# Kernel optimization log

Measured on AMD Instinct MI355X. Metric: run time of the kernel, lower is better.

Reference implementation:

```python
import functools
import jax, jax.numpy as jnp
from jax import lax

D_MODEL = 2048
BATCH = 4
SEQ = 2048
DEPTH = 1
DEC_BATCH = 32
DEC_SEQ = 1
PAST_LEN = 16384

MIX_WIDTH = D_MODEL
ATTN_WIDTH = MIX_WIDTH // 2
GMLP_WIDTH = MIX_WIDTH - ATTN_WIDTH
HEAD_DIM = 64
N_HEADS = ATTN_WIDTH // HEAD_DIM
N_KV_HEADS = 4
GQA_GROUP = N_HEADS // N_KV_HEADS
KV_WIDTH = N_KV_HEADS * HEAD_DIM
WINDOW = 128
ROPE_THETA = 500000.0
ROPE_DIM = HEAD_DIM // 4
CHUNK = 128
GMLP_GROUP_DIM = 128
N_GMLP_GROUPS = GMLP_WIDTH // GMLP_GROUP_DIM
D_FF = ((8 * D_MODEL // 3 + 127) // 128) * 128
N_SUB = 3
ALPHA = (2.0 * DEPTH) ** 0.25
BETA = (8.0 * DEPTH) ** -0.25
LN_EPS = 1e-5
Q_END = ATTN_WIDTH
K_END = Q_END + KV_WIDTH
V_END = K_END + KV_WIDTH
U_END = V_END + GMLP_WIDTH
IN_WIDTH = U_END + GMLP_WIDTH


def layer_norm(x, g, b):
    xf = x.astype(jnp.float32)
    mu = xf.mean(-1, keepdims=True)
    var = jnp.square(xf - mu).mean(-1, keepdims=True)
    return ((xf - mu) * lax.rsqrt(var + LN_EPS) * g + b).astype(x.dtype)


def rms_norm(x, g):
    xf = x.astype(jnp.float32)
    return (xf * lax.rsqrt(jnp.square(xf).mean(-1, keepdims=True) + LN_EPS) * g).astype(x.dtype)


def partial_rope(x, pos):
    half = ROPE_DIM // 2
    inv = ROPE_THETA ** (-(jnp.arange(half, dtype=jnp.float32) * 2.0) / ROPE_DIM)
    ang = pos.astype(jnp.float32)[:, None] * inv[None, :]
    cos = jnp.cos(ang)[None, :, None, :]
    sin = jnp.sin(ang)[None, :, None, :]
    xr = x[..., :ROPE_DIM].astype(jnp.float32)
    x1, x2 = xr[..., :half], xr[..., half:]
    rot = jnp.concatenate([x1 * cos - x2 * sin, x2 * cos + x1 * sin], -1).astype(x.dtype)
    return jnp.concatenate([rot, x[..., ROPE_DIM:]], -1)


def sink_attention(q, k, v, mask, sinks):
    s = jnp.einsum('...qkgd,...ckd->...kgqc', q.astype(jnp.float32), k.astype(jnp.float32)) * (HEAD_DIM ** -0.5)
    s = jnp.where(mask, s, -jnp.inf)
    sink = sinks.astype(jnp.float32).reshape(N_KV_HEADS, GQA_GROUP, 1, 1)
    m = jnp.maximum(s.max(-1, keepdims=True), sink)
    p = jnp.exp(s - m)
    w = p / (p.sum(-1, keepdims=True) + jnp.exp(sink - m))
    return jnp.einsum('...kgqc,...ckd->...qkgd', w.astype(v.dtype), v)


def spatial_mix(vn, w_s, b_s):
    t = vn.shape[-3]
    w = jnp.where(jnp.tril(jnp.ones((t, t), dtype=bool)), w_s[:, :t, :t], 0.0).astype(vn.dtype)
    mix = jnp.einsum('gij,...jgd->...igd', w, vn)
    return mix + b_s[:, :t].T[:, :, None].astype(vn.dtype)


def gmlp_branch(pu, pv, gn_g, gn_b, w_s, b_s):
    u = jax.nn.gelu(pu)
    v = jax.nn.gelu(pv)
    grp = v.shape[:-1] + (N_GMLP_GROUPS, GMLP_GROUP_DIM)
    vn = layer_norm(v.reshape(grp), gn_g.reshape(N_GMLP_GROUPS, GMLP_GROUP_DIM), gn_b.reshape(N_GMLP_GROUPS, GMLP_GROUP_DIM))
    gated = u.reshape(grp) * spatial_mix(vn, w_s, b_s)
    return gated.reshape(u.shape), vn.reshape(v.shape)


def split_projection(p):
    return p[..., :Q_END], p[..., Q_END:K_END], p[..., K_END:V_END], p[..., V_END:U_END], p[..., U_END:IN_WIDTH]


def mix_output(attn, gm, out_g, w_o):
    merged = jnp.concatenate([rms_norm(attn, out_g[:ATTN_WIDTH]), rms_norm(gm, out_g[ATTN_WIDTH:])], -1)
    return merged @ w_o


def mixer_prompt(h, w_in, sinks, gn_g, gn_b, w_s, b_s, out_g, w_o):
    b, s, _ = h.shape
    q, k, v, pu, pv = split_projection(h @ w_in)
    pos = jnp.arange(s)
    q = partial_rope(q.reshape(b, s, N_HEADS, HEAD_DIM), pos)
    k = partial_rope(k.reshape(b, s, N_KV_HEADS, HEAD_DIM), pos)
    v = v.reshape(b, s, N_KV_HEADS, HEAD_DIM)
    nb = s // WINDOW
    qb = q.reshape(b, nb, WINDOW, N_KV_HEADS, GQA_GROUP, HEAD_DIM)

    def band_keys(t):
        prev = jnp.concatenate([jnp.zeros_like(t[:, :WINDOW]), t[:, :-WINDOW]], 1)
        return jnp.concatenate([prev.reshape(b, nb, WINDOW, N_KV_HEADS, HEAD_DIM),
                                t.reshape(b, nb, WINDOW, N_KV_HEADS, HEAD_DIM)], 2)

    kb, vb = band_keys(k), band_keys(v)
    qi = jnp.arange(WINDOW)[:, None]
    ci = jnp.arange(2 * WINDOW)[None, :]
    rel = WINDOW + qi - ci
    band = (rel >= 0) & (rel < WINDOW)
    valid = band[None] & ((jnp.arange(nb)[:, None, None] > 0) | (ci >= WINDOW)[None])
    attn = sink_attention(qb, kb, vb, valid[:, None, None], sinks).reshape(b, s, ATTN_WIDTH)
    nc = s // CHUNK
    gm, _ = gmlp_branch(pu.reshape(b, nc, CHUNK, GMLP_WIDTH), pv.reshape(b, nc, CHUNK, GMLP_WIDTH), gn_g, gn_b, w_s, b_s)
    gm = gm.reshape(b, s, GMLP_WIDTH)
    buf = min(WINDOW, s)
    return mix_output(attn, gm, out_g, w_o), (k[:, s - buf:], v[:, s - buf:])


def mixer_sample(h, cache_k, cache_v, w_in, sinks, gn_g, gn_b, w_s, b_s, out_g, w_o):
    b, t, _ = h.shape
    buf = cache_k.shape[1]
    q, k, v, pu, pv = split_projection(h @ w_in)
    pos = PAST_LEN + jnp.arange(t)
    q = partial_rope(q.reshape(b, t, N_HEADS, HEAD_DIM), pos)
    k = partial_rope(k.reshape(b, t, N_KV_HEADS, HEAD_DIM), pos)
    v = v.reshape(b, t, N_KV_HEADS, HEAD_DIM)
    k_all = jnp.concatenate([cache_k.astype(k.dtype), k], 1)
    v_all = jnp.concatenate([cache_v.astype(v.dtype), v], 1)
    kpos = PAST_LEN - buf + jnp.arange(buf + t)
    rel = pos[:, None] - kpos[None, :]
    mask = (rel >= 0) & (rel < WINDOW)
    attn = sink_attention(q.reshape(b, t, N_KV_HEADS, GQA_GROUP, HEAD_DIM), k_all, v_all, mask[None, None], sinks)
    attn = attn.reshape(b, t, ATTN_WIDTH)
    gm, vn = gmlp_branch(pu, pv, gn_g, gn_b, w_s, b_s)
    return mix_output(attn, gm, out_g, w_o), (k_all[:, t:], v_all[:, t:], vn)


def swiglu(h, w_up, w_down):
    up = h @ w_up
    return (jax.nn.silu(up[..., D_FF:]) * up[..., :D_FF]) @ w_down


def run_layer(x, c, mixer, w_ada, b_ada, ln_g, ln_b, w_up, w_down):
    mod = (jax.nn.silu(c) @ w_ada + b_ada).reshape(c.shape[0], N_SUB, 3, D_MODEL)
    shift, scale, gate = mod[:, :, 0, None], mod[:, :, 1, None], mod[:, :, 2, None]

    def modulate(t, i):
        return t * (1.0 + scale[:, i]) + shift[:, i]

    x = layer_norm(ALPHA * x + 0.5 * gate[:, 0] * swiglu(modulate(x, 0), w_up[0], w_down[0]), ln_g[0], ln_b[0])
    mixed, states = mixer(modulate(x, 1))
    x = layer_norm(ALPHA * x + gate[:, 1] * mixed, ln_g[1], ln_b[1])
    x = layer_norm(ALPHA * x + 0.5 * gate[:, 2] * swiglu(modulate(x, 2), w_up[1], w_down[1]), ln_g[2], ln_b[2])
    return x, states


def setup_inputs(seed: int = 0) -> dict:
    key = jax.random.key(seed)
    ks = jax.random.split(key, 22)
    buf = min(WINDOW, PAST_LEN)

    def nrm(k, shape, scale=1.0):
        return scale * jax.random.normal(k, shape, jnp.float32)

    return {
        "x_prompt": nrm(ks[0], (BATCH, SEQ, D_MODEL)),
        "x_sample": nrm(ks[1], (DEC_BATCH, DEC_SEQ, D_MODEL)),
        "cache_k_win": nrm(ks[2], (DEPTH, DEC_BATCH, buf, N_KV_HEADS, HEAD_DIM)),
        "cache_v_win": nrm(ks[3], (DEPTH, DEC_BATCH, buf, N_KV_HEADS, HEAD_DIM)),
        "c_prompt": nrm(ks[4], (BATCH, D_MODEL)),
        "c_sample": nrm(ks[5], (DEC_BATCH, D_MODEL)),
        "w_ada": nrm(ks[6], (DEPTH, D_MODEL, N_SUB * 3 * D_MODEL), 0.5 * D_MODEL ** -0.5),
        "b_ada": nrm(ks[7], (DEPTH, N_SUB * 3 * D_MODEL), 0.02),
        "ln_g": 1.0 + nrm(ks[8], (DEPTH, N_SUB, D_MODEL), 0.02),
        "ln_b": nrm(ks[9], (DEPTH, N_SUB, D_MODEL), 0.02),
        "w_ffn_up": nrm(ks[10], (DEPTH, 2, D_MODEL, 2 * D_FF), D_MODEL ** -0.5),
        "w_ffn_down": nrm(ks[11], (DEPTH, 2, D_FF, D_MODEL), BETA * D_FF ** -0.5),
        "w_in": nrm(ks[12], (DEPTH, D_MODEL, IN_WIDTH), D_MODEL ** -0.5),
        "attn_sinks": nrm(ks[13], (DEPTH, N_HEADS), 0.5),
        "gmlp_norm_g": 1.0 + nrm(ks[14], (DEPTH, GMLP_WIDTH), 0.02),
        "gmlp_norm_b": nrm(ks[15], (DEPTH, GMLP_WIDTH), 0.02),
        "w_spatial": nrm(ks[16], (DEPTH, N_GMLP_GROUPS, CHUNK, CHUNK), CHUNK ** -0.5),
        "b_spatial": 1.0 + nrm(ks[17], (DEPTH, N_GMLP_GROUPS, CHUNK), 0.02),
        "out_norm_g": 1.0 + nrm(ks[18], (DEPTH, MIX_WIDTH), 0.02),
        "w_o": nrm(ks[19], (DEPTH, MIX_WIDTH, D_MODEL), BETA * MIX_WIDTH ** -0.5),
    }


def reference(x_prompt, x_sample, cache_k_win, cache_v_win, c_prompt, c_sample, w_ada, b_ada, ln_g, ln_b,
              w_ffn_up, w_ffn_down, w_in, attn_sinks, gmlp_norm_g, gmlp_norm_b, w_spatial, b_spatial,
              out_norm_g, w_o):
    yp, ys = x_prompt, x_sample
    kp, vp, kss, vss, gvs = [], [], [], [], []
    for l in range(DEPTH):
        mix_w = (w_in[l], attn_sinks[l], gmlp_norm_g[l], gmlp_norm_b[l], w_spatial[l], b_spatial[l], out_norm_g[l], w_o[l])
        common = (w_ada[l], b_ada[l], ln_g[l], ln_b[l], w_ffn_up[l], w_ffn_down[l])
        yp, (k_new, v_new) = run_layer(yp, c_prompt, functools.partial(mixer_prompt, w_in=mix_w[0], sinks=mix_w[1], gn_g=mix_w[2], gn_b=mix_w[3], w_s=mix_w[4], b_s=mix_w[5], out_g=mix_w[6], w_o=mix_w[7]), *common)
        ys, (k_s, v_s, gv_s) = run_layer(ys, c_sample, functools.partial(mixer_sample, cache_k=cache_k_win[l], cache_v=cache_v_win[l], w_in=mix_w[0], sinks=mix_w[1], gn_g=mix_w[2], gn_b=mix_w[3], w_s=mix_w[4], b_s=mix_w[5], out_g=mix_w[6], w_o=mix_w[7]), *common)
        kp.append(k_new)
        vp.append(v_new)
        kss.append(k_s)
        vss.append(v_s)
        gvs.append(gv_s)
    return (yp, ys, jnp.stack(kp), jnp.stack(vp), jnp.stack(kss), jnp.stack(vss), jnp.stack(gvs))
```

## Files before the change

### kernel.hip

```cpp
#include <hip/hip_runtime.h>
#include <hip/hip_cooperative_groups.h>
#include <cstdio>
#include <cstdint>
namespace cg = cooperative_groups;
#ifndef DUP_P0
#define DUP_P0 0
#endif
#ifndef DUP_UP
#define DUP_UP 0
#endif
#ifndef DUP_DN
#define DUP_DN 0
#endif
#ifndef DUP_MIX
#define DUP_MIX 0
#endif
#ifndef DUP_IN
#define DUP_IN 0
#endif
#ifndef DUP_WO
#define DUP_WO 0
#endif
#ifndef DUP_ROW
#define DUP_ROW 0
// ... 74 lines not shown
            for (int m = 0; m < 4; ++m)
#pragma unroll
                for (int n = 0; n < 2; ++n) acc[a][b][m][n] = (f32x4){0.f, 0.f, 0.f, 0.f};
    bf16x8 At[4][2], B0[2][2], B1[2][2];
    const char* cA = (const char*)g.A + (size_t)cur.pm * tstep; const char* cB = (const char*)g.Bt + (size_t)cur.pn * tstep;
    S.a_ready(cur);
    if constexpr (SP2) {
        PG8_STAGE(PG8_SB(0, 0), cB, voffB); PG8_STAGE(PG8_SB(0, 1), cB + hstep, voffB); PG8_STAGE(PG8_SA(0, 0), cA, voffA); PG8_STAGE(PG8_SA(0, 1), cA + hstep, voffA);
        if (wr == 1) PG8_BAR;
        PG8_WAIT_V(2); PG8_BAR;
        PG8_STAGE(PG8_SB(1, 0), cB + kstep, voffB); PG8_STAGE(PG8_SA(1, 0), cA + kstep, voffA); PG8_STAGE(PG8_SB(1, 1), cB + hstep + kstep, voffB);
        PG8_WAIT_V(6); PG8_BAR;
    } else {
        PG8_STAGE(PG8_SB(0, 0), cB, voffB); PG8_STAGE(PG8_SA(0, 0), cA, voffA); PG8_STAGE(PG8_SB(0, 1), cB + hstep, voffB); PG8_STAGE(PG8_SA(0, 1), cA + hstep, voffA);
        if (wr == 1) PG8_BAR;
        PG8_WAIT_V(4); PG8_BAR;
        PG8_STAGE(PG8_SB(1, 0), cB + kstep, voffB); PG8_STAGE(PG8_SA(1, 0), cA + kstep, voffA); PG8_STAGE(PG8_SB(1, 1), cB + hstep + kstep, voffB);
        PG8_WAIT_V(6); PG8_BAR;
    }
    for (;;) {
        const bool has_next = S.next(ui + 1, nxt);
        const char* nA = has_next ? (const char*)g.A + (size_t)nxt.pm * tstep : cA; const char* nB = has_next ? (const char*)g.Bt + (size_t)nxt.pn * tstep : cB;
        for (int t = 0; t < nt; t += 2) {
            const bool last = (t == nt - 2);
            const char* a1 = cA + (size_t)(t + 1) * kstep;
            const char* a2 = last ? nA : cA + (size_t)(t + 2) * kstep; const char* b2 = last ? nB : cB + (size_t)(t + 2) * kstep;
            const char* a3 = a2 + kstep; const char* b3 = b2 + kstep;
            if (last && has_next) S.a_ready(nxt);
            if constexpr (SP2) {
            PG8_LDB(B0, 0, 0); PG8_LDB(B1, 0, 1); PG8_SCHED; PG8_LDA(At, 0, 0); PG8_STAGE(PG8_SA(1, 1), a1 + hstep, voffA);
            PG8_WAIT_V(8); PG8_WAIT_L(0); PG8_BAR; PG8_MMA(0, 0, At, B0); PG8_MMA(0, 1, At, B1); PG8_BAR; PG8_SCHED;
            PG8_LDA(At, 0, 1); PG8_STAGE(PG8_SB(0, 0), b2, voffB); PG8_STAGE(PG8_SB(0, 1), b2 + hstep, voffB); PG8_STAGE(PG8_SA(0, 0), a2, voffA);
            PG8_WAIT_V(8); PG8_WAIT_L(0); PG8_BAR; PG8_MMA(1, 0, At, B0); PG8_MMA(1, 1, At, B1); PG8_BAR; PG8_SCHED;
            PG8_LDB(B0, 1, 0); PG8_LDB(B1, 1, 1); PG8_SCHED; PG8_LDA(At, 1, 0); PG8_STAGE(PG8_SA(0, 1), a2 + hstep, voffA);
            PG8_WAIT_V(8); PG8_WAIT_L(0); PG8_BAR; PG8_MMA(0, 0, At, B0); PG8_MMA(0, 1, At, B1); PG8_BAR; PG8_SCHED;
            PG8_LDA(At, 1, 1); PG8_STAGE(PG8_SB(1, 0), b3, voffB); PG8_STAGE(PG8_SB(1, 1), b3 + hstep, voffB); PG8_STAGE(PG8_SA(1, 0), a3, voffA);
            PG8_WAIT_V(8); PG8_WAIT_L(0); PG8_BAR; PG8_MMA(1, 0, At, B0); PG8_MMA(1, 1, At, B1); PG8_BAR; PG8_SCHED;
            } else {
            PG8_LDB(B0, 0, 0); PG8_SCHED; PG8_LDA(At, 0, 0); PG8_STAGE(PG8_SA(1, 1), a1 + hstep, voffA);
            PG8_WAIT_L(8); PG8_BAR; PG8_WAIT_L(0); PG8_MMA(0, 0, At, B0); PG8_BAR; PG8_SCHED;
            PG8_LDB(B1, 0, 1); PG8_STAGE(PG8_SB(0, 0), b2, voffB);
            PG8_BAR; PG8_WAIT_L(0); PG8_MMA(0, 1, At, B1); PG8_BAR;
            PG8_LDA(At, 0, 1); PG8_STAGE(PG8_SA(0, 0), a2, voffA);
            PG8_BAR; PG8_WAIT_L(0); PG8_MMA(1, 0, At, B0); PG8_BAR; PG8_SCHED;
            PG8_STAGE(PG8_SB(0, 1), b2 + hstep, voffB);
            PG8_WAIT_V(6); PG8_BAR; PG8_MMA(1, 1, At, B1); PG8_BAR;
            PG8_LDB(B0, 1, 0); PG8_SCHED; PG8_LDA(At, 1, 0); PG8_STAGE(PG8_SA(0, 1), a2 + hstep, voffA);
            PG8_WAIT_L(8); PG8_BAR; PG8_WAIT_L(0); PG8_MMA(0, 0, At, B0); PG8_BAR; PG8_SCHED;
            PG8_LDB(B1, 1, 1); PG8_STAGE(PG8_SB(1, 0), b3, voffB);
            PG8_BAR; PG8_WAIT_L(0); PG8_MMA(0, 1, At, B1); PG8_BAR;
            PG8_LDA(At, 1, 1); PG8_STAGE(PG8_SA(1, 0), a3, voffA);
            PG8_BAR; PG8_WAIT_L(0); PG8_MMA(1, 0, At, B0); PG8_BAR; PG8_SCHED;
            PG8_STAGE(PG8_SB(1, 1), b3 + hstep, voffB);
            PG8_WAIT_V(6); PG8_BAR; PG8_MMA(1, 1, At, B1); PG8_BAR;
            }
        }
        if constexpr (FP8) asm volatile("s_nop 15\n\ts_nop 15\n\ts_nop 15\n\ts_nop 15" ::: "memory");
        if constexpr (ALIGN_EPI) { if (wr == 0) PG8_BAR; }
        if constexpr (!Epi::AFTER_DRAIN) { E(acc, cur, wr, wc, fr, fq); S.done(cur); }
        if (!has_next) break;
#pragma unroll
        for (int a = 0; a < 2; ++a)
#pragma unroll
            for (int b = 0; b < 2; ++b)
#pragma unroll
                for (int m = 0; m < 4; ++m)
#pragma unroll
                    for (int n = 0; n < 2; ++n) acc[a][b][m][n] = (f32x4){0.f, 0.f, 0.f, 0.f};
        cur = nxt; cA = nA; cB = nB; ++ui;
        if constexpr (ALIGN_EPI) { if (wr == 1) PG8_BAR; }
    }
    PG8_WAIT_V(0);
    if constexpr (!ALIGN_EPI) { if (wr == 0) PG8_BAR; }
    PG8_BAR;
    if constexpr (Epi::AFTER_DRAIN) { E.fused(acc, cur, wr, wc, fr, fq, lds, wid, lane); S.done(cur); }
#undef PG8_SA
#undef PG8_SB
#undef PG8_STAGE
#undef PG8_LDA
#undef PG8_LDB
#undef PG8_MMA
#undef PG8_WAIT_V
#undef PG8_WAIT_L
#undef PG8_BAR
#undef PG8_SCHED
}
}
#define LAS __attribute__((address_space(3)))
typedef unsigned short bf16_t;
typedef short bf16x8 __attribute__((ext_vector_type(8)));
typedef float f32x4 __attribute__((ext_vector_type(4)));
typedef float f32x16 __attribute__((ext_vector_type(16)));
typedef unsigned u32x4 __attribute__((ext_vector_type(4)));
typedef unsigned u32x2 __attribute__((ext_vector_type(2)));

constexpr int DM = 2048, SEQ = 2048, MP = 8192, NS = 32, MT = MP + NS, MPAD = 8448;
constexpr int DFF = 5504, NUP = 2 * DFF, INW = 3584, NMOD = 18432, NC = 36;
constexpr int DFFP = 5632;
constexpr float W_UP_SCALE = 32.f, W_DN_SCALE = 64.f, ACT_SCALE = 4.f, W_O_SCALE = 64.f;
constexpr float ALPHA = 1.189207115002721f;
constexpr float LN_EPS = 1e-5f;
constexpr int LDS_BYTES = 147456;
constexpr size_t OFF_YP = 0, OFF_YS = 16777216, OFF_KWP = OFF_YS + 65536, OFF_VWP = OFF_KWP + 131072, OFF_KWS = OFF_VWP + 131072, OFF_VWS = OFF_KWS + 1048576, OFF_GVS = OFF_VWS + 1048576;
constexpr size_t MiB = 1u << 20;
constexpr size_t WS_CTL = 0, WS_MOD = 1 * MiB, WS_ROPE = 4 * MiB, WS_SS = 5 * MiB, WS_WUP = 8 * MiB, WS_WDN = 96 * MiB, WS_WIN = 140 * MiB, WS_WO = 154 * MiB,
                 WS_H = 162 * MiB, WS_ACT = 196 * MiB, WS_Y = 286 * MiB, WS_X1 = 352 * MiB, WS_Q = 418 * MiB, WS_U = 436 * MiB, WS_GV = 453 * MiB, WS_K = 470 * MiB, WS_V = 475 * MiB,
                 WS_MIX = 480 * MiB, WS_H8 = 514 * MiB, WS_END = 532 * MiB;
constexpr size_t WS_PART = WS_Y + 40 * MiB;
constexpr size_t WUP_ELEMS = (size_t)NUP * DM, WDN_ELEMS = (size_t)DM * DFF, WDN8_BYTES = (size_t)DM * DFFP;

struct Args { const float* in[20]; float* out; unsigned char* ws; };
typedef const Args __attribute__((address_space(4)))* KArgsPtr;

__device__ __forceinline__ unsigned pk2(float lo, float hi) { return pg8::cvt_pk_bf16(lo, hi); }
__device__ __forceinline__ float bf2f(unsigned short b) { return __builtin_bit_cast(float, (unsigned)b << 16); }
__device__ __forceinline__ float bflo(unsigned w) { return __builtin_bit_cast(float, w << 16); }
__device__ __forceinline__ float bfhi(unsigned w) { return __builtin_bit_cast(float, w & 0xffff0000u); }
__device__ __forceinline__ float wave_sum(float v) {
#pragma unroll
    for (int o = 1; o < 64; o <<= 1) v += __shfl_xor(v, o);
    return v;
}
// ... 11 lines not shown
#define MFMA16(A, B, C) __builtin_amdgcn_mfma_f32_16x16x32_bf16((A), (B), (C), 0, 0, 0)

using pg8::Unit;
struct EpiSwiGLU {
    static constexpr bool PERM = true, AFTER_DRAIN = false, MIDK = false;
    unsigned char* O;
    __device__ __forceinline__ void operator()(const f32x4 (&acc)[2][2][4][2], const Unit& u, int wr, int wc, int fr, int fq) const {
        const int row0 = u.pm * 256 + wr * 64 + fr, col0 = u.pn * 128 + wc * 32 + 8 * fq;
        constexpr float IS = 1.f / W_UP_SCALE, OS = ACT_SCALE / W_UP_SCALE;
#pragma unroll
        for (int ai = 0; ai < 2; ++ai)
#pragma unroll
            for (int m = 0; m < 4; ++m) {
                unsigned char* rowp = O + (unsigned)(row0 + ai * 128 + m * 16) * (unsigned)DFFP + (unsigned)col0;
                const f32x4 v0 = acc[ai][0][m][0] * OS, v1 = acc[ai][0][m][1] * OS, g0 = acc[ai][1][m][0] * IS, g1 = acc[ai][1][m][1] * IS;
                u32x2 w;
                w.x = pk4_fp8(silu_f(g0[0]) * v0[0], silu_f(g0[1]) * v0[1], silu_f(g0[2]) * v0[2], silu_f(g0[3]) * v0[3]);
                w.y = pk4_fp8(silu_f(g1[0]) * v1[0], silu_f(g1[1]) * v1[1], silu_f(g1[2]) * v1[2], silu_f(g1[3]) * v1[3]);
                *(u32x2*)rowp = w;
            }
    }
};
template <bool XB  > struct EpiResid {
    static constexpr bool PERM = false, AFTER_DRAIN = false;
    const void* xres; bf16_t* Y; const float* gate; float coef;
    __device__ __forceinline__ void operator()(const f32x4 (&acc)[2][2][4][2], const Unit& u, int wr, int wc, int fr, int fq) const {
        const int b = u.pm >> 3, col0 = u.pn * 256 + wc * 32 + 4 * fq, row0 = u.pm * 256 + wr * 64 + fr;
        f32x4 g4[2][2];
#pragma unroll
        for (int bj = 0; bj < 2; ++bj)
#pragma unroll
            for (int n = 0; n < 2; ++n) g4[bj][n] = *(const f32x4*)(gate + (size_t)b * NMOD + col0 + bj * 128 + n * 16) * coef;
#pragma unroll
        for (int ai = 0; ai < 2; ++ai)
#pragma unroll
            for (int m = 0; m < 4; ++m) {
                const unsigned off = (unsigned)(row0 + ai * 128 + m * 16) * (unsigned)DM + (unsigned)col0;
#pragma unroll
                for (int bj = 0; bj < 2; ++bj)
#pragma unroll
                    for (int n = 0; n < 2; ++n) {
                        f32x4 xr;
                        if (XB) { const u32x2 xw = *(const u32x2*)((const bf16_t*)xres + off + bj * 128 + n * 16); xr = (f32x4){bflo(xw.x), bfhi(xw.x), bflo(xw.y), bfhi(xw.y)}; }
                        else xr = *(const f32x4*)((const float*)xres + off + bj * 128 + n * 16);
                        const f32x4 y = xr * ALPHA + g4[bj][n] * acc[ai][bj][m][n]; u32x2 wv; wv.x = pk2(y[0], y[1]); wv.y = pk2(y[2], y[3]);
                        *(u32x2*)(Y + off + bj * 128 + n * 16) = wv;
                    }
            }
    }
};
struct EpiInProj {
    static constexpr bool PERM = false, AFTER_DRAIN = false;
    bf16_t *Q, *Kb, *Vb, *U, *GV; const float* rope; float* out;
    __device__ __forceinline__ void operator()(const f32x4 (&acc)[2][2][4][2], const Unit& u, int wr, int wc, int fr, int fq) const {
        const int pn = u.pn, pm = u.pm; const bool samp = (pm == 32);
        const unsigned cl = wc * 32 + 4 * fq;
        if (pn < 6) {
            bf16_t* dst = pn < 4 ? Q + pn * 256 : (pn == 4 ? Kb : Vb);
            const unsigned ld = pn < 4 ? 1024u : 256u;
            const float qs = pn < 4 ? 0.125f : 1.f;
            const bool rot = (pn != 5) && ((wc & 1) == 0);
            float* wout = out + (samp ? (pn == 4 ? OFF_KWS : OFF_VWS) : (pn == 4 ? OFF_KWP : OFF_VWP));
#pragma unroll
            for (int ai = 0; ai < 2; ++ai)
#pragma unroll
                for (int m = 0; m < 4; ++m) {
                    const unsigned rowl = ai * 128 + wr * 64 + m * 16 + fr, row = pm * 256 + rowl;
                    f32x4 cs = {1.f, 1.f, 1.f, 1.f}, sn = {0.f, 0.f, 0.f, 0.f};
                    if (rot) { const unsigned pi = samp ? 2048u : (row & 2047u); cs = *(const f32x4*)(rope + pi * 16u + 4u * (fq & 1)); sn = *(const f32x4*)(rope + pi * 16u + 8u + 4u * (fq & 1)); }
                    const bool wwin = (pn >= 4) && (samp ? (rowl < (unsigned)NS) : ((pm & 7) == 7 && ai == 1));
                    const unsigned wrow = samp ? (rowl * 128u + 127u) : ((unsigned)(pm >> 3) * 128u + rowl - 128u);
#pragma unroll
                    for (int bj = 0; bj < 2; ++bj)
#pragma unroll
                        for (int n = 0; n < 2; ++n) {
// ... 68 lines not shown
        }
    }
    LAS float* red = (LAS float*)(lds + 69632);
    for (int ww = 0; ww < 8; ++ww) {
        if (w == ww) {
#pragma unroll
            for (int nt = 0; nt < 4; ++nt)
#pragma unroll
                for (int mt = 0; mt < 3; ++mt)
#pragma unroll
                    for (int rg = 0; rg < 4; ++rg) {
                        const int idx = (16 * mt + fr) * 132 + 64 * g + 16 * fq + 4 * rg + nt;
                        if (kq == 0) red[idx] = acc[nt][mt][rg]; else red[idx] += acc[nt][mt][rg];
                    }
        }
        __syncthreads();
    }
    float* mod = (float*)(a->ws + WS_MOD);
    for (int e = tid; e < NC * 128; e += 512) { const int r = e >> 7, c = e & 127; mod[(size_t)r * NMOD + c0 + c] = red[r * 132 + c] + a->in[7][c0 + c]; }
    __syncthreads();
}
constexpr int I_UP = (DM / 64) * (NUP / 32), I_DN = (DFF / 64) * (DM / 32), I_IN = (DM / 64) * (INW / 32), I_WO = (DM / 64) * (DM / 32);
constexpr int N_TR = 2 * I_UP + 2 * I_DN + I_IN + I_WO;
constexpr int N_UP1_DEF = 2304;
constexpr int N_TR_P0 = 2 * I_UP - N_UP1_DEF + I_IN;
constexpr int N_TR_TAIL = 2048;
struct TrItem { const float* src; unsigned char* dst; int N, rowb; float scale; };
__device__ __forceinline__ void tr_decode(KArgsPtr a, int it, int lane, TrItem& d) {
    const float* W; unsigned char* WT; int N, kind = 0, r = it, rowb, esz; float scale = 0.f;
    if (r < 2 * I_UP) { const int l = r >= I_UP ? 1 : 0; r -= l * I_UP; W = a->in[10] + (size_t)l * WUP_ELEMS; WT = a->ws + WS_WUP + (size_t)l * WUP_ELEMS; rowb = DM; esz = 1; N = NUP; kind = 1; scale = W_UP_SCALE; }
    else if ((r -= 2 * I_UP) < 2 * I_DN) { const int l = r >= I_DN ? 1 : 0; r -= l * I_DN; W = a->in[11] + (size_t)l * WDN_ELEMS; WT = a->ws + WS_WDN + (size_t)l * WDN8_BYTES; rowb = DFFP; esz = 1; N = DM; scale = W_DN_SCALE; }
    else if ((r -= 2 * I_DN) < I_IN) { W = a->in[12]; WT = a->ws + WS_WIN; rowb = 2 * DM; esz = 2; N = INW; }
    else { r -= I_IN; W = a->in[19]; WT = a->ws + WS_WO; rowb = DM; esz = 1; N = DM; scale = W_O_SCALE; }
    const int nblk = N / 32, kb = r / nblk, nb = r - kb * nblk, k0 = 64 * kb, n0 = 32 * nb;
    int d0 = n0;
    if (kind) { const int bj = n0 >= DFF ? 1 : 0, q = n0 - bj * DFF; d0 = 256 * (q >> 7) + 128 * bj + (q & 127); }
    d.src = W + (size_t)(k0 + (lane >> 5)) * N + n0 + (lane & 31);
    d.dst = WT + (size_t)(d0 + (lane >> 3)) * rowb + (size_t)(k0 + 8 * (lane & 7)) * esz;
    d.N = N; d.rowb = rowb; d.scale = scale;
}
__device__ __forceinline__ void tr_load(const TrItem& d, float (&v)[32]) {
#pragma unroll
    for (int i = 0; i < 32; ++i) v[i] = __builtin_nontemporal_load(d.src + (size_t)(2 * i) * d.N);
}
__device__ __forceinline__ void tr_store(const TrItem& d, const float (&v)[32], LAS float* scr, int lane) {
#pragma unroll
    for (int i = 0; i < 32; ++i) scr[(2 * i + (lane >> 5)) * 33 + (lane & 31)] = v[i];
// ... 129 lines not shown
    for (int j = 0; j < 8; ++j) {
        const unsigned c = 64u * j + lane; const f32x4 x = v[j] * rstd * g4[c] + b4[c]; if (final_out) xo[c] = x; else { u32x2 xw; xw.x = pk2(x[0], x[1]); xw.y = pk2(x[2], x[3]); xb[c] = xw; }
        if (!final_out) { const f32x4 h = x * (scl[c] + 1.f) + sh[c];
            if (next_sub == 2) ho8[c] = pk4_fp8(h[0], h[1], h[2], h[3]);
            else { u32x2 wv; wv.x = pk2(h[0], h[1]); wv.y = pk2(h[2], h[3]); ho[c] = wv; } }
        if (j & 1) asm volatile("" ::: "memory");
    }
}
__device__ __forceinline__ void ln_phase(KArgsPtr a, LAS unsigned char* lds, int tid, int li, bool final_out, int next_sub) {
    const unsigned lane = tid & 63; const int gw = blockIdx.x * 8 + __builtin_amdgcn_readfirstlane(tid >> 6), NGW = gridDim.x * 8;
    const bf16_t* Y = (const bf16_t*)(a->ws + WS_Y); const bf16_t* X1 = (const bf16_t*)(a->ws + WS_X1);
    for (int r0 = gw; r0 < MP; r0 += 4 * NGW) {
        f32x4 v[4][8];
#pragma unroll
        for (int q = 0; q < 4; ++q) { const int row = r0 + q * NGW; if (row < MP) { const u32x2* yr = (const u32x2*)(Y + (size_t)row * DM);
#pragma unroll
            for (int j = 0; j < 8; ++j) { const u32x2 yw = yr[64u * j + lane]; v[q][j] = (f32x4){bflo(yw.x), bfhi(yw.x), bflo(yw.y), bfhi(yw.y)}; } } }
#pragma unroll
        for (int q = 0; q < 4; ++q) { const int row = r0 + q * NGW; if (row < MP) ln_finish(a, v[q], row, lane, li, final_out, next_sub); }
    }
    const int w = __builtin_amdgcn_readfirstlane(tid >> 6);
    LAS float* red = (LAS float*)lds;
    for (int t = blockIdx.x; t < NS; t += gridDim.x) {
        const int row = MP + t; const float coef = (li == 1) ? 1.0f / W_O_SCALE : 0.5f / (W_DN_SCALE * ACT_SCALE);
        const unsigned c = 64u * w + lane;
        const f32x4* xs = (const f32x4*)(a->in[1] + (size_t)t * DM); const u32x2* xsb = (const u32x2*)(X1 + (size_t)row * DM);
        const f32x4* gt = (const f32x4*)(mod_row(a, row, li) + 4096);
        const f32x4* pp = (const f32x4*)((const float*)(a->ws + WS_PART) + (size_t)t * DM);
        const f32x4 sm = (pp[c] + pp[c + 32 * 512]) + (pp[c + 64 * 512] + pp[c + 96 * 512]);
        f32x4 xv; if (li == 0) xv = xs[c]; else { const u32x2 xw = xsb[c]; xv = (f32x4){bflo(xw.x), bfhi(xw.x), bflo(xw.y), bfhi(xw.y)}; }
        f32x4 v = xv * ALPHA + gt[c] * coef * sm;
        const float s = wave_sum((v[0] + v[1]) + (v[2] + v[3]));
        if (lane == 0) red[w] = s;
        __syncthreads();
        const float mean = (((red[0] + red[1]) + (red[2] + red[3])) + ((red[4] + red[5]) + (red[6] + red[7]))) * (1.f / DM);
        v = v - mean;
        const float q = wave_sum((v[0] * v[0] + v[1] * v[1]) + (v[2] * v[2] + v[3] * v[3]));
        if (lane == 0) red[8 + w] = q;
        __syncthreads();
        const float rstd = 1.f / sqrtf((((red[8] + red[9]) + (red[10] + red[11])) + ((red[12] + red[13]) + (red[14] + red[15]))) * (1.f / DM) + LN_EPS);
        const f32x4* g4 = (const f32x4*)(a->in[8] + li * DM); const f32x4* b4 = (const f32x4*)(a->in[9] + li * DM);
        const f32x4 x = v * rstd * g4[c] + b4[c];
        if (final_out) ((f32x4*)(a->out + OFF_YS + (size_t)t * DM))[c] = x;
        else {
            u32x2 xw; xw.x = pk2(x[0], x[1]); xw.y = pk2(x[2], x[3]); ((u32x2*)(a->ws + WS_X1 + (size_t)row * DM * 2))[c] = xw;
            const f32x4* sh = (const f32x4*)mod_row(a, row, next_sub); const f32x4* scl = sh + 512;
            const f32x4 h = x * (scl[c] + 1.f) + sh[c];
            if (next_sub == 2) ((unsigned*)(a->ws + WS_H8 + (size_t)row * DM))[c] = pk4_fp8(h[0], h[1], h[2], h[3]);
            else { u32x2 hw; hw.x = pk2(h[0], h[1]); hw.y = pk2(h[2], h[3]); ((u32x2*)(a->ws + WS_H + (size_t)row * DM * 2))[c] = hw; }
        }
        __syncthreads();
    }
// ... 137 lines not shown
    const float inv = 1.f / (sum + __expf(sink - mx));
    f32x4 o[4];
#pragma unroll
    for (int dt = 0; dt < 4; ++dt) o[dt] = (f32x4){0.f, 0.f, 0.f, 0.f};
#pragma unroll
    for (int st = 0; st < 5; ++st) {
        u32x4 pw; pw.x = pk2(s[2 * st][0], s[2 * st][1]); pw.y = pk2(s[2 * st][2], s[2 * st][3]);
        if (st < 4) { pw.z = pk2(s[2 * st + 1][0], s[2 * st + 1][1]); pw.w = pk2(s[2 * st + 1][2], s[2 * st + 1][3]); } else { pw.z = 0u; pw.w = 0u; }
        const bf16x8 pf = __builtin_bit_cast(bf16x8, pw);
        const int ca = 16 * (w + 2 * st) + 4 * fq, cb = ca + 16;
#pragma unroll
        for (int dt = 0; dt < 4; ++dt) {
            const LAS bf16_t* vp = Vl + 16 * dt + fr;
            u32x4 vw;
            vw.x = (unsigned)vp[(ca + 0) * 72] | ((unsigned)vp[(ca + 1) * 72] << 16); vw.y = (unsigned)vp[(ca + 2) * 72] | ((unsigned)vp[(ca + 3) * 72] << 16);
            if (st < 4) { vw.z = (unsigned)vp[(cb + 0) * 72] | ((unsigned)vp[(cb + 1) * 72] << 16); vw.w = (unsigned)vp[(cb + 2) * 72] | ((unsigned)vp[(cb + 3) * 72] << 16); } else { vw.z = 0u; vw.w = 0u; }
            o[dt] = MFMA16(__builtin_bit_cast(bf16x8, vw), pf, o[dt]);
        }
    }
    float ssq = 0.f;
#pragma unroll
    for (int dt = 0; dt < 4; ++dt) {
        const f32x4 v = o[dt] * inv; ssq += (v[0] * v[0] + v[1] * v[1]) + (v[2] * v[2] + v[3] * v[3]);
        u32x2 wv; wv.x = pk2(v[0], v[1]); wv.y = pk2(v[2], v[3]);
        *(u32x2*)(MIX + qrow * DM + h * 64 + 16 * dt + 4 * fq) = wv;
    }
    ssq += __shfl_xor(ssq, 16); ssq += __shfl_xor(ssq, 32);
    if (fq == 0) SS[qrow * 24 + h] = ssq;
}
__device__ __forceinline__ void gmlp_item(KArgsPtr a, LAS unsigned char* lds, int item, int tid) {
    const int g = item & 7, ch = (item >> 3) & 15, b = item >> 7; const size_t r0 = (size_t)b * SEQ + ch * 128;
    const bf16_t* GV = (const bf16_t*)(a->ws + WS_GV); const bf16_t* U = (const bf16_t*)(a->ws + WS_U);
    bf16_t* MIX = (bf16_t*)(a->ws + WS_MIX); float* SS = (float*)(a->ws + WS_SS);
    LAS bf16_t* vT = (LAS bf16_t*)lds;
    const int w = __builtin_amdgcn_readfirstlane(tid >> 6), lane = tid & 63, fr = lane & 15, fq = lane >> 4;
    const int irow = 16 * w + fr;
    const int nks = (16 * w + 15) / 32 + 1;
    const float* Wrow = a->in[16] + ((size_t)g * 128 + irow) * 128;
    f32x4 wq[4][2];
#pragma unroll
    for (int ks = 0; ks < 4; ++ks) if (ks < nks) { wq[ks][0] = *(const f32x4*)(Wrow + ks * 32 + 8 * fq); wq[ks][1] = *(const f32x4*)(Wrow + ks * 32 + 8 * fq + 4); }
    const size_t row = r0 + irow;
    u32x2 uw[8];
#pragma unroll
    for (int ct = 0; ct < 8; ++ct) uw[ct] = *(const u32x2*)(U + row * 1024 + g * 128 + 16 * ct + 4 * fq);
    const float bsp = a->in[17][g * 128 + irow];
    {
        const int p = tid >> 2, qd = tid & 3;
// ... 17 lines not shown
        for (int i = 0; i < 32; i += 2) {
            const unsigned pr = pk2(x[i] * rstd * gg[i] + gb[i], x[i + 1] * rstd * gg[i + 1] + gb[i + 1]);
            vT[(32 * qd + i) * 136 + p] = (bf16_t)(pr & 0xffffu); vT[(32 * qd + i + 1) * 136 + p] = (bf16_t)(pr >> 16);
        }
    }
    __syncthreads();
    f32x4 acc[8];
#pragma unroll
    for (int ct = 0; ct < 8; ++ct) acc[ct] = (f32x4){0.f, 0.f, 0.f, 0.f};
#pragma unroll
    for (int ks = 0; ks < 4; ++ks) if (ks < nks) {
        const int j0 = ks * 32 + 8 * fq;
        const f32x4 w0 = wq[ks][0], w1 = wq[ks][1];
        const bf16x8 wf = pack8(j0 + 0 <= irow ? w0[0] : 0.f, j0 + 1 <= irow ? w0[1] : 0.f, j0 + 2 <= irow ? w0[2] : 0.f, j0 + 3 <= irow ? w0[3] : 0.f,
                                j0 + 4 <= irow ? w1[0] : 0.f, j0 + 5 <= irow ? w1[1] : 0.f, j0 + 6 <= irow ? w1[2] : 0.f, j0 + 7 <= irow ? w1[3] : 0.f);
#pragma unroll
        for (int ct = 0; ct < 8; ++ct) { const bf16x8 vf = *(const LAS bf16x8*)(vT + (16 * ct + fr) * 136 + ks * 32 + 8 * fq); acc[ct] = MFMA16(vf, wf, acc[ct]); }
    }
    float ssq = 0.f;
#pragma unroll
    for (int ct = 0; ct < 8; ++ct) {
        const float o0 = bflo(uw[ct].x) * (acc[ct][0] + bsp), o1 = bfhi(uw[ct].x) * (acc[ct][1] + bsp), o2 = bflo(uw[ct].y) * (acc[ct][2] + bsp), o3 = bfhi(uw[ct].y) * (acc[ct][3] + bsp);
        ssq += (o0 * o0 + o1 * o1) + (o2 * o2 + o3 * o3);
        u32x2 wv; wv.x = pk2(o0, o1); wv.y = pk2(o2, o3);
        *(u32x2*)(MIX + row * DM + 1024 + g * 128 + 16 * ct + 4 * fq) = wv;
    }
    ssq += __shfl_xor(ssq, 16); ssq += __shfl_xor(ssq, 32);
    if (fq == 0) SS[row * 24 + 16 + g] = ssq;
    __syncthreads();
}
__device__ __forceinline__ void sattn_wave(KArgsPtr a, LAS float* wl, int si, int lane) {
    const int bs = si >> 4, h = si & 15, kvh = h >> 2; const size_t row = MP + bs;
    const bf16_t* Q = (const bf16_t*)(a->ws + WS_Q); const bf16_t* Kb = (const bf16_t*)(a->ws + WS_K); const bf16_t* Vb = (const bf16_t*)(a->ws + WS_V);
    bf16_t* MIX = (bf16_t*)(a->ws + WS_MIX); float* SS = (float*)(a->ws + WS_SS);
    LAS float* ql = wl; LAS float* pl = wl + 64;
    const float qv = bf2f(Q[row * 1024 + h * 64 + lane]);
    ql[lane] = qv;
    const float dotnew = wave_sum(qv * bf2f(Kb[row * 256 + kvh * 64 + lane]));
    const float* ck = a->in[2] + (size_t)bs * 128 * 256 + kvh * 64; const float* cv = a->in[3] + (size_t)bs * 128 * 256 + kvh * 64;
    const int j0 = lane + 1, j1 = (lane + 65 < 128) ? (lane + 65) : 127;
    float s0 = 0.f, s1 = 0.f;
#pragma unroll
    for (int hf = 0; hf < 2; ++hf) {
        f32x4 k0[8], k1[8];
#pragma unroll
        for (int d4 = 0; d4 < 8; ++d4) { k0[d4] = *(const f32x4*)(ck + (size_t)j0 * 256 + 32 * hf + 4 * d4); k1[d4] = *(const f32x4*)(ck + (size_t)j1 * 256 + 32 * hf + 4 * d4); }
#pragma unroll
        for (int d4 = 0; d4 < 8; ++d4) {
            const f32x4 qq = *(const LAS f32x4*)(ql + 32 * hf + 4 * d4);
            s0 += (qq[0] * k0[d4][0] + qq[1] * k0[d4][1]) + (qq[2] * k0[d4][2] + qq[3] * k0[d4][3]);
            s1 += (qq[0] * k1[d4][0] + qq[1] * k1[d4][1]) + (qq[2] * k1[d4][2] + qq[3] * k1[d4][3]);
        }
    }
    if (lane == 63) s1 = dotnew;
    const float sink = a->in[13][h];
    const float mx = fmaxf(wave_max(fmaxf(s0, s1)), sink);
    const float p0 = __expf(s0 - mx), p1 = __expf(s1 - mx);
    const float denom = wave_sum(p0 + p1) + __expf(sink - mx);
    pl[lane] = p0; pl[lane + 64] = p1;
    float o = 0.f;
    const float vnew = bf2f(Vb[row * 256 + kvh * 64 + lane]);
    for (int jb = 0; jb < 128; jb += 32) {
        float vv[32];
#pragma unroll
        for (int u = 0; u < 32; ++u) { const int j = jb + u; vv[u] = cv[(size_t)(j < 127 ? j + 1 : 127) * 256 + lane]; }
#pragma unroll
        for (int u = 0; u < 32; ++u) { const int j = jb + u; o += pl[j] * (j < 127 ? vv[u] : vnew); }
    }
    o = o / denom;
    const unsigned pr = pk2(o, 0.f);
    MIX[row * DM + h * 64 + lane] = (bf16_t)(pr & 0xffffu);
    const float ss = wave_sum(o * o);
    if (lane == 0) SS[row * 24 + h] = ss;
}
__device__ __forceinline__ void sgmlp_wave(KArgsPtr a, int bs, int lane) {
    const size_t row = MP + bs;
    const bf16_t* GV = (const bf16_t*)(a->ws + WS_GV); const bf16_t* U = (const bf16_t*)(a->ws + WS_U);
    bf16_t* MIX = (bf16_t*)(a->ws + WS_MIX); float* SS = (float*)(a->ws + WS_SS);
    unsigned gwv[8], uwv[8]; float gn0[8], gn1[8], gb0[8], gb1[8], wsv[8], bsv[8], og0[8], og1[8];
#pragma unroll
    for (int g = 0; g < 8; ++g) {
        const int c = g * 128 + 2 * lane;
        gwv[g] = *(const unsigned*)(GV + row * 1024 + c); uwv[g] = *(const unsigned*)(U + row * 1024 + c);
        gn0[g] = a->in[14][c]; gn1[g] = a->in[14][c + 1]; gb0[g] = a->in[15][c]; gb1[g] = a->in[15][c + 1];
        wsv[g] = a->in[16][(size_t)g * 128 * 128]; bsv[g] = a->in[17][g * 128];
    }
#pragma unroll
    for (int g = 0; g < 8; ++g) {
        const int c = g * 128 + 2 * lane;
        float x0 = bflo(gwv[g]), x1 = bfhi(gwv[g]);
        const float mean = wave_sum(x0 + x1) * (1.f / 128.f); x0 -= mean; x1 -= mean;
        const float rstd = 1.f / sqrtf(wave_sum(x0 * x0 + x1 * x1) * (1.f / 128.f) + LN_EPS);
        const float v0 = x0 * rstd * gn0[g] + gb0[g], v1 = x1 * rstd * gn1[g] + gb1[g];
        a->out[OFF_GVS + (size_t)bs * 1024 + c] = v0; a->out[OFF_GVS + (size_t)bs * 1024 + c + 1] = v1;
        const float o0 = bflo(uwv[g]) * (wsv[g] * v0 + bsv[g]), o1 = bfhi(uwv[g]) * (wsv[g] * v1 + bsv[g]);
        *(unsigned*)(MIX + row * DM + 1024 + c) = pk2(o0, o1);
        const float ss = wave_sum(o0 * o0 + o1 * o1);
        if (lane == 0) SS[row * 24 + 16 + g] = ss;
    }
}
__device__ __forceinline__ void mix_phase(KArgsPtr a, LAS unsigned char* lds, int tid) {
    const int NA = 1024, NG = 512, NSA = 64, NSG = 4, NTOT = NA + NG + NSA + NSG;
    const int w = __builtin_amdgcn_readfirstlane(tid >> 6), lane = tid & 63;
    int it = blockIdx.x;
    {
        AttnRegs R, Rn;
        if (it < NA) attn_load(a, it, tid, R);
        while (it < NA) {
            attn_stage(lds, tid, R);
            __syncthreads();
            const int itn = it + gridDim.x;
            if (itn < NA) attn_load(a, itn, tid, Rn);
            attn_compute(a, lds, it, tid, R.qf);
            __syncthreads();
            R = Rn; it = itn;
        }
    }
    for (; it < NTOT; it += gridDim.x) {
        if (it < NA + NG) gmlp_item(a, lds, it - NA, tid);
// ... 137 lines not shown
    GRID_SYNC();
    ln_phase(LA, lds, tid, 0, false, 1);
#endif
#endif
    GRID_SYNC();
    { pg8::Gemm g{H, WIN, MPAD, INW, DM}; pg8::StaticOrder S; S.init(MPAD, INW, G, c);
      EpiInProj E{(bf16_t*)(LA->ws + WS_Q), (bf16_t*)(LA->ws + WS_K), (bf16_t*)(LA->ws + WS_V), (bf16_t*)(LA->ws + WS_U), (bf16_t*)(LA->ws + WS_GV), (const float*)(LA->ws + WS_ROPE), LA->out};

#ifndef NO_IN
      pg8::gemm_phase<EpiInProj, pg8::StaticOrder, true, true>(lds, g, S, E);
#endif
      { const int rem = ((MPAD / 256) * (INW / 256)) % G; const int bi_ = rem != 0 ? c - rem : c, nb_ = rem != 0 ? G - rem : G;
        if (rem == 0 || c >= rem) { tr_deferred(LA, lds, tid, 2 * I_UP + 2 * I_DN + I_IN, I_WO, bi_, nb_); tr_deferred(LA, lds, tid, 2 * I_UP - N_UP1_DEF, N_UP1_DEF, bi_, nb_); } }
    }
    GRID_SYNC();
#ifndef NO_MIX
    mix_phase(LA, lds, tid);
#if DUP_MIX
    GRID_SYNC();
    mix_phase(LA, lds, tid);
#endif
#endif
    GRID_SYNC();
#ifndef NO_ROW
    merge_phase(LA, tid);
#if DUP_ROW
    GRID_SYNC();
    merge_phase(LA, tid);
#endif
#endif
    GRID_SYNC();
#ifndef NO_WO
    { pg8::Gemm g{(const bf16_t*)(LA->ws + WS_H8), (const bf16_t*)(LA->ws + WS_WO), MP, DM, DM / 2}; pg8::StaticOrder S; S.init(MP, DM, G, c); EpiResid<true> E{X1, Y, mod + 1 * 6144 + 4096, 1.0f / W_O_SCALE};
      small_part<true>(lds, tid, LA->ws + WS_H8 + (size_t)MP * DM, LA->ws + WS_WO, DM, PARTP);
      pg8::gemm_phase<EpiResid<true>, pg8::StaticOrder, true, true, true>(lds, g, S, E); }
#endif
    GRID_SYNC();
#ifndef NO_ROW
    ln_phase(LA, lds, tid, 1, false, 2);
#endif
    GRID_SYNC();
#ifndef NO_UP
    UP_PHASE(1)
#if DUP_UP
    GRID_SYNC();
    UP_PHASE(1)
#endif
#endif
    GRID_SYNC();
#ifndef NO_DN
    DOWN_PHASE(1, 2, X1, true)
#if DUP_DN
    GRID_SYNC();
    DOWN_PHASE(1, 2, X1, true)
#endif
#endif
    GRID_SYNC();
#ifndef DUP_SYNC
// ... 41 lines not shown
```

Measured before the change: 1.024 ms.

## Fuse mixer RMS-norm into W_o GEMM via per-row scaling, drop merge phase

Mixer producers now write the gain-scaled fp8 operand for the output projection straight into the W_o input buffer, instead of bf16 into an intermediate that a separate merge pass normalises. The per-group RMS factors are built from the saved sums of squares into an LDS table. The GEMM rescales its accumulators at mid-K (attention half versus gMLP half) and applies the gMLP factor in the epilogue. This removes one full-grid phase, its grid sync and an extra pass over the mix activations. It adds per-row scaling inside the GEMM loop and an extra fp8 scaling factor, which could affect accuracy. It also changes the deferred-transpose split count.

```diff
diff --git a/kernel.hip b/kernel.hip
--- a/kernel.hip
+++ b/kernel.hip
@@ -120,6 +120,7 @@
         const bool has_next = S.next(ui + 1, nxt);
         const char* nA = has_next ? (const char*)g.A + (size_t)nxt.pm * tstep : cA; const char* nB = has_next ? (const char*)g.Bt + (size_t)nxt.pn * tstep : cB;
         for (int t = 0; t < nt; t += 2) {
+            if constexpr (Epi::MIDK) { if (t == nt / 2) E.mid(acc, ui, wr, fr); }
             const bool last = (t == nt - 2);
             const char* a1 = cA + (size_t)(t + 1) * kstep;
             const char* a2 = last ? nA : cA + (size_t)(t + 2) * kstep; const char* b2 = last ? nB : cB + (size_t)(t + 2) * kstep;
@@ -155,7 +156,7 @@
         }
         if constexpr (FP8) asm volatile("s_nop 15\n\ts_nop 15\n\ts_nop 15\n\ts_nop 15" ::: "memory");
         if constexpr (ALIGN_EPI) { if (wr == 0) PG8_BAR; }
-        if constexpr (!Epi::AFTER_DRAIN) { E(acc, cur, wr, wc, fr, fq); S.done(cur); }
+        if constexpr (!Epi::AFTER_DRAIN) { if constexpr (Epi::MIDK) E(acc, cur, wr, wc, fr, fq, ui); else E(acc, cur, wr, wc, fr, fq); S.done(cur); }
         if (!has_next) break;
 #pragma unroll
         for (int a = 0; a < 2; ++a)
@@ -195,7 +196,7 @@
 constexpr int DM = 2048, SEQ = 2048, MP = 8192, NS = 32, MT = MP + NS, MPAD = 8448;
 constexpr int DFF = 5504, NUP = 2 * DFF, INW = 3584, NMOD = 18432, NC = 36;
 constexpr int DFFP = 5632;
-constexpr float W_UP_SCALE = 32.f, W_DN_SCALE = 64.f, ACT_SCALE = 4.f, W_O_SCALE = 64.f;
+constexpr float W_UP_SCALE = 32.f, W_DN_SCALE = 64.f, ACT_SCALE = 4.f, W_O_SCALE = 64.f, MIX_SCALE = 4.f;
 constexpr float ALPHA = 1.189207115002721f;
 constexpr float LN_EPS = 1e-5f;
 constexpr int LDS_BYTES = 147456;
@@ -253,7 +254,7 @@
     }
 };
 template <bool XB  > struct EpiResid {
-    static constexpr bool PERM = false, AFTER_DRAIN = false;
+    static constexpr bool PERM = false, AFTER_DRAIN = false, MIDK = false;
     const void* xres; bf16_t* Y; const float* gate; float coef;
     __device__ __forceinline__ void operator()(const f32x4 (&acc)[2][2][4][2], const Unit& u, int wr, int wc, int fr, int fq) const {
         const int b = u.pm >> 3, col0 = u.pn * 256 + wc * 32 + 4 * fq, row0 = u.pm * 256 + wr * 64 + fr;
@@ -280,8 +281,63 @@
             }
     }
 };
+struct EpiResidMix {
+    static constexpr bool PERM = false, AFTER_DRAIN = false, MIDK = true;
+    const bf16_t* xres; bf16_t* Y; const float* gate; const LAS float* rs;
+    __device__ __forceinline__ void mid(f32x4 (&acc)[2][2][4][2], int ui, int wr, int fr) const {
+#pragma unroll
+        for (int ai = 0; ai < 2; ++ai)
+#pragma unroll
+            for (int m = 0; m < 4; ++m) {
+                const float f = rs[((ui & 3) * 256 + ai * 128 + wr * 64 + m * 16 + fr) * 2];
+#pragma unroll
+                for (int bj = 0; bj < 2; ++bj)
+#pragma unroll
+                    for (int n = 0; n < 2; ++n) acc[ai][bj][m][n] = acc[ai][bj][m][n] * f;
+            }
+    }
+    __device__ __forceinline__ void operator()(const f32x4 (&acc)[2][2][4][2], const Unit& u, int wr, int wc, int fr, int fq, int ui) const {
+        const int b = u.pm >> 3, col0 = u.pn * 256 + wc * 32 + 4 * fq, row0 = u.pm * 256 + wr * 64 + fr;
+        f32x4 g4[2][2];
+#pragma unroll
+        for (int bj = 0; bj < 2; ++bj)
+#pragma unroll
+            for (int n = 0; n < 2; ++n) g4[bj][n] = *(const f32x4*)(gate + (size_t)b * NMOD + col0 + bj * 128 + n * 16) * (1.0f / (W_O_SCALE * MIX_SCALE));
+#pragma unroll
+        for (int ai = 0; ai < 2; ++ai)
+#pragma unroll
+            for (int m = 0; m < 4; ++m) {
+                const unsigned off = (unsigned)(row0 + ai * 128 + m * 16) * (unsigned)DM + (unsigned)col0;
+                const float rg = rs[((ui & 3) * 256 + ai * 128 + wr * 64 + m * 16 + fr) * 2 + 1];
+#pragma unroll
+                for (int bj = 0; bj < 2; ++bj)
+#pragma unroll
+                    for (int n = 0; n < 2; ++n) {
+                        const u32x2 xw = *(const u32x2*)(xres + off + bj * 128 + n * 16);
+                        const f32x4 xr = (f32x4){bflo(xw.x), bfhi(xw.x), bflo(xw.y), bfhi(xw.y)};
+                        const f32x4 y = xr * ALPHA + g4[bj][n] * (acc[ai][bj][m][n] * rg); u32x2 wv; wv.x = pk2(y[0], y[1]); wv.y = pk2(y[2], y[3]);
+                        *(u32x2*)(Y + off + bj * 128 + n * 16) = wv;
+                    }
+            }
+    }
+};
+__device__ __forceinline__ void rs_table(KArgsPtr a, LAS float* rs, const pg8::StaticOrder& S, int tid) {
+    const float* SS = (const float*)(a->ws + WS_SS);
+    const int rl = tid >> 1, hf = tid & 1;
+    Unit u;
+    for (int i = 0; i < 4 && S.next(i, u); ++i) {
+        const f32x4* sp = (const f32x4*)(SS + (size_t)(u.pm * 256 + rl) * 24);
+        float sum;
+        if (hf == 0) { const f32x4 a0 = sp[0], a1 = sp[1], a2 = sp[2], a3 = sp[3]; sum = ((a0[0] + a0[1]) + (a0[2] + a0[3])) + ((a1[0] + a1[1]) + (a1[2] + a1[3])) + ((a2[0] + a2[1]) + (a2[2] + a2[3])) + ((a3[0] + a3[1]) + (a3[2] + a3[3])); }
+        else { const f32x4 b0 = sp[4], b1 = sp[5]; sum = ((b0[0] + b0[1]) + (b0[2] + b0[3])) + ((b1[0] + b1[1]) + (b1[2] + b1[3])); }
+        const float r = 1.f / sqrtf(sum * (1.f / 1024.f) + LN_EPS);
+        const float other = __shfl_xor(r, 1);
+        if (hf == 0) { rs[(i * 256 + rl) * 2] = r / other; rs[(i * 256 + rl) * 2 + 1] = other; }
+    }
+    __syncthreads();
+}
 struct EpiInProj {
-    static constexpr bool PERM = false, AFTER_DRAIN = false;
+    static constexpr bool PERM = false, AFTER_DRAIN = false, MIDK = false;
     bf16_t *Q, *Kb, *Vb, *U, *GV; const float* rope; float* out;
     __device__ __forceinline__ void operator()(const f32x4 (&acc)[2][2][4][2], const Unit& u, int wr, int wc, int fr, int fq) const {
         const int pn = u.pn, pm = u.pm; const bool samp = (pm == 32);
@@ -396,7 +452,7 @@
 }
 constexpr int I_UP = (DM / 64) * (NUP / 32), I_DN = (DFF / 64) * (DM / 32), I_IN = (DM / 64) * (INW / 32), I_WO = (DM / 64) * (DM / 32);
 constexpr int N_TR = 2 * I_UP + 2 * I_DN + I_IN + I_WO;
-constexpr int N_UP1_DEF = 2304;
+constexpr int N_UP1_DEF = 4096;
 constexpr int N_TR_P0 = 2 * I_UP - N_UP1_DEF + I_IN;
 constexpr int N_TR_TAIL = 2048;
 struct TrItem { const float* src; unsigned char* dst; int N, rowb; float scale; };
@@ -572,12 +628,18 @@
     const int w = __builtin_amdgcn_readfirstlane(tid >> 6);
     LAS float* red = (LAS float*)lds;
     for (int t = blockIdx.x; t < NS; t += gridDim.x) {
-        const int row = MP + t; const float coef = (li == 1) ? 1.0f / W_O_SCALE : 0.5f / (W_DN_SCALE * ACT_SCALE);
+        const int row = MP + t; const float coef = (li == 1) ? 1.0f / (W_O_SCALE * MIX_SCALE) : 0.5f / (W_DN_SCALE * ACT_SCALE);
         const unsigned c = 64u * w + lane;
+        float ra = 1.f, rg = 1.f;
+        if (li == 1) {
+            const float sv = (lane < 24) ? ((const float*)(a->ws + WS_SS))[(size_t)row * 24 + lane] : 0.f;
+            const float sa = wave_sum(lane < 16 ? sv : 0.f), sg = wave_sum(lane >= 16 ? sv : 0.f);
+            ra = 1.f / sqrtf(sa * (1.f / 1024.f) + LN_EPS); rg = 1.f / sqrtf(sg * (1.f / 1024.f) + LN_EPS);
+        }
         const f32x4* xs = (const f32x4*)(a->in[1] + (size_t)t * DM); const u32x2* xsb = (const u32x2*)(X1 + (size_t)row * DM);
         const f32x4* gt = (const f32x4*)(mod_row(a, row, li) + 4096);
         const f32x4* pp = (const f32x4*)((const float*)(a->ws + WS_PART) + (size_t)t * DM);
-        const f32x4 sm = (pp[c] + pp[c + 32 * 512]) + (pp[c + 64 * 512] + pp[c + 96 * 512]);
+        const f32x4 sm = (pp[c] + pp[c + 32 * 512]) * ra + (pp[c + 64 * 512] + pp[c + 96 * 512]) * rg;
         f32x4 xv; if (li == 0) xv = xs[c]; else { const u32x2 xw = xsb[c]; xv = (f32x4){bflo(xw.x), bfhi(xw.x), bflo(xw.y), bfhi(xw.y)}; }
         f32x4 v = xv * ALPHA + gt[c] * coef * sm;
         const float s = wave_sum((v[0] + v[1]) + (v[2] + v[3]));
@@ -761,8 +823,8 @@
 #pragma unroll
     for (int dt = 0; dt < 4; ++dt) {
         const f32x4 v = o[dt] * inv; ssq += (v[0] * v[0] + v[1] * v[1]) + (v[2] * v[2] + v[3] * v[3]);
-        u32x2 wv; wv.x = pk2(v[0], v[1]); wv.y = pk2(v[2], v[3]);
-        *(u32x2*)(MIX + qrow * DM + h * 64 + 16 * dt + 4 * fq) = wv;
+        const f32x4 vg = v * *(const f32x4*)(a->in[18] + h * 64 + 16 * dt + 4 * fq) * MIX_SCALE;
+        *(unsigned*)(a->ws + WS_H8 + qrow * DM + h * 64 + 16 * dt + 4 * fq) = pk4_fp8(vg[0], vg[1], vg[2], vg[3]);
     }
     ssq += __shfl_xor(ssq, 16); ssq += __shfl_xor(ssq, 32);
     if (fq == 0) SS[qrow * 24 + h] = ssq;
@@ -826,8 +888,8 @@
     for (int ct = 0; ct < 8; ++ct) {
         const float o0 = bflo(uw[ct].x) * (acc[ct][0] + bsp), o1 = bfhi(uw[ct].x) * (acc[ct][1] + bsp), o2 = bflo(uw[ct].y) * (acc[ct][2] + bsp), o3 = bfhi(uw[ct].y) * (acc[ct][3] + bsp);
         ssq += (o0 * o0 + o1 * o1) + (o2 * o2 + o3 * o3);
-        u32x2 wv; wv.x = pk2(o0, o1); wv.y = pk2(o2, o3);
-        *(u32x2*)(MIX + row * DM + 1024 + g * 128 + 16 * ct + 4 * fq) = wv;
+        const f32x4 og = *(const f32x4*)(a->in[18] + 1024 + g * 128 + 16 * ct + 4 * fq) * MIX_SCALE;
+        *(unsigned*)(a->ws + WS_H8 + row * DM + 1024 + g * 128 + 16 * ct + 4 * fq) = pk4_fp8(o0 * og[0], o1 * og[1], o2 * og[2], o3 * og[3]);
     }
     ssq += __shfl_xor(ssq, 16); ssq += __shfl_xor(ssq, 32);
     if (fq == 0) SS[row * 24 + 16 + g] = ssq;
@@ -872,8 +934,7 @@
         for (int u = 0; u < 32; ++u) { const int j = jb + u; o += pl[j] * (j < 127 ? vv[u] : vnew); }
     }
     o = o / denom;
-    const unsigned pr = pk2(o, 0.f);
-    MIX[row * DM + h * 64 + lane] = (bf16_t)(pr & 0xffffu);
+    *(unsigned char*)(a->ws + WS_H8 + row * DM + h * 64 + lane) = (unsigned char)(pk4_fp8(o * a->in[18][h * 64 + lane] * MIX_SCALE, 0.f, 0.f, 0.f) & 0xffu);
     const float ss = wave_sum(o * o);
     if (lane == 0) SS[row * 24 + h] = ss;
 }
@@ -898,7 +959,7 @@
         const float v0 = x0 * rstd * gn0[g] + gb0[g], v1 = x1 * rstd * gn1[g] + gb1[g];
         a->out[OFF_GVS + (size_t)bs * 1024 + c] = v0; a->out[OFF_GVS + (size_t)bs * 1024 + c + 1] = v1;
         const float o0 = bflo(uwv[g]) * (wsv[g] * v0 + bsv[g]), o1 = bfhi(uwv[g]) * (wsv[g] * v1 + bsv[g]);
-        *(unsigned*)(MIX + row * DM + 1024 + c) = pk2(o0, o1);
+        *(unsigned short*)(a->ws + WS_H8 + row * DM + 1024 + c) = (unsigned short)(pk4_fp8(o0 * a->in[18][1024 + c] * MIX_SCALE, o1 * a->in[18][1024 + c + 1] * MIX_SCALE, 0.f, 0.f) & 0xffffu);
         const float ss = wave_sum(o0 * o0 + o1 * o1);
         if (lane == 0) SS[row * 24 + 16 + g] = ss;
     }
@@ -1082,18 +1143,13 @@
 #endif
 #endif
     GRID_SYNC();
-#ifndef NO_ROW
-    merge_phase(LA, tid);
-#if DUP_ROW
-    GRID_SYNC();
-    merge_phase(LA, tid);
-#endif
-#endif
-    GRID_SYNC();
 #ifndef NO_WO
-    { pg8::Gemm g{(const bf16_t*)(LA->ws + WS_H8), (const bf16_t*)(LA->ws + WS_WO), MP, DM, DM / 2}; pg8::StaticOrder S; S.init(MP, DM, G, c); EpiResid<true> E{X1, Y, mod + 1 * 6144 + 4096, 1.0f / W_O_SCALE};
+    { pg8::Gemm g{(const bf16_t*)(LA->ws + WS_H8), (const bf16_t*)(LA->ws + WS_WO), MP, DM, DM / 2}; pg8::StaticOrder S; S.init(MP, DM, G, c);
+      LAS float* rs = (LAS float*)(lds + 131072 + 1024);
+      rs_table(LA, rs, S, tid);
+      EpiResidMix E{X1, Y, mod + 1 * 6144 + 4096, rs};
       small_part<true>(lds, tid, LA->ws + WS_H8 + (size_t)MP * DM, LA->ws + WS_WO, DM, PARTP);
-      pg8::gemm_phase<EpiResid<true>, pg8::StaticOrder, true, true, true>(lds, g, S, E); }
+      pg8::gemm_phase<EpiResidMix, pg8::StaticOrder, true, true, true>(lds, g, S, E); }
 #endif
     GRID_SYNC();
 #ifndef NO_ROW
```

New measurement: 1.005 ms. About the same (-1.8%).
